# Optimization experiments

Measured on AMD Instinct MI355X. Metric: run time of the kernel, lower is better.

The kernel has to match this reference:

```python
"""Two-layer interleaved hybrid decoder trunk (causal).

Layer 0: gated linear attention (GLA, chunked, low-rank data-dependent key-dim decay).
Layer 1: sliding-window grouped-query softmax attention (window 128) with learned
         per-head attention sinks, computed over banded 128-query blocks, NoPE.
Each layer: x <- LN(alpha*x + mixer(x)); x <- LN(alpha*x + sqReLU-MLP(x));
            x <- x + sigmoid(x Wg + bg) * (p[i] Wp)   (per-layer input embedding).

Inputs:  x (BATCH, SEQ, D_MODEL) float32, p (DEPTH, BATCH, SEQ, 256) float32, weights.
Output:  (BATCH, SEQ, D_MODEL).
"""
import jax, jax.numpy as jnp
from jax import lax

D_MODEL = 1024
BATCH = 8
SEQ = 4096
DEPTH = 2

PLE_DIM = 256
N_MIXERS = 2
N_GLA_LAYERS = (DEPTH + 1) // 2
N_SWA_LAYERS = DEPTH // 2

GLA_HEADS = 4
GLA_DK = D_MODEL // 2 // GLA_HEADS
GLA_DV = D_MODEL // GLA_HEADS
GLA_LOWRANK = 16
GLA_TAU = 16.0
GLA_CHUNK = 64
GLA_IN_COLS = 2 * GLA_HEADS * GLA_DK + 2 * GLA_HEADS * GLA_DV + GLA_LOWRANK

SWA_HEAD_DIM = 64
SWA_Q_HEADS = D_MODEL // SWA_HEAD_DIM
SWA_KV_HEADS = 4
SWA_WINDOW = 128
SWA_BLOCK = 128
SWA_IN_COLS = (SWA_Q_HEADS + 2 * SWA_KV_HEADS) * SWA_HEAD_DIM

D_FF = 4 * D_MODEL

DEEPNORM_ALPHA = (2.0 * DEPTH) ** 0.25
DEEPNORM_BETA = (8.0 * DEPTH) ** -0.25
LN_EPS = 1e-5
RMS_EPS = 1e-5


def layer_norm(x, g, b):
    xf = x.astype(jnp.float32)
    mu = jnp.mean(xf, axis=-1, keepdims=True)
    var = jnp.mean(jnp.square(xf - mu), axis=-1, keepdims=True)
    return ((xf - mu) * lax.rsqrt(var + LN_EPS) * g.astype(jnp.float32) + b.astype(jnp.float32)).astype(x.dtype)


def gla_mixer(x, w_in, w_gk_up, b_gk, norm_g, w_out):
    '''Gated linear attention: S_t = diag(a_t) S_{t-1} + k_t v_t^T, o_t = q_t S_t.'''
    B, S, _ = x.shape
    H, DK, DV, C = GLA_HEADS, GLA_DK, GLA_DV, GLA_CHUNK
    nc = S // C
    f32 = jnp.float32
    proj = x @ w_in
    q, k, v, r, gk_low = jnp.split(
        proj, [H * DK, 2 * H * DK, 2 * H * DK + H * DV, 2 * H * DK + 2 * H * DV], axis=-1)
    log_a = jax.nn.log_sigmoid((gk_low @ w_gk_up + b_gk).astype(f32)) / GLA_TAU

    def to_chunks(t, d):
        return t.astype(f32).reshape(B, nc, C, H, d).transpose(1, 0, 3, 2, 4)

    qc = to_chunks(q, DK) * (DK ** -0.5)
    kc = to_chunks(k, DK)
    vc = to_chunks(v, DV)
    gc = to_chunks(log_a, DK)
    causal = jnp.tril(jnp.ones((C, C), dtype=bool))[:, :, None]

    def step(state, inp):
        qb, kb, vb, gb = inp
        bcum = jnp.cumsum(gb, axis=2)
        b_last = bcum[:, :, -1:, :]
        o_inter = jnp.einsum('bhcd,bhde->bhce', qb * jnp.exp(bcum), state)
        diff = bcum[:, :, :, None, :] - bcum[:, :, None, :, :]
        decay = jnp.exp(jnp.where(causal, diff, -jnp.inf))
        attn = jnp.einsum('bhid,bhjd,bhijd->bhij', qb, kb, decay)
        o = o_inter + jnp.einsum('bhij,bhje->bhie', attn, vb)
        new_state = jnp.exp(b_last[:, :, 0, :])[..., None] * state + jnp.einsum(
            'bhcd,bhce->bhde', kb * jnp.exp(b_last - bcum), vb)
        return new_state, o

    state0 = jnp.zeros((B, H, DK, DV), f32)
    _, oc = lax.scan(step, state0, (qc, kc, vc, gc))
    o = oc.transpose(1, 0, 3, 2, 4).reshape(B, S, H, DV)
    o = o * lax.rsqrt(jnp.mean(o * o, axis=-1, keepdims=True) + RMS_EPS) * norm_g.astype(f32)
    o = o.reshape(B, S, H * DV) * jax.nn.silu(r.astype(f32))
    return o.astype(x.dtype) @ w_out


def swa_mixer(x, w_qkv, b_qkv, sinks, w_out, b_out):
    '''Causal sliding-window GQA with per-head sink logits, banded 128-query blocks.'''
    B, S, _ = x.shape
    Hq, Hkv, hd, BLK = SWA_Q_HEADS, SWA_KV_HEADS, SWA_HEAD_DIM, SWA_BLOCK
    G = Hq // Hkv
    nb = S // BLK
    f32 = jnp.float32
    qkv = x @ w_qkv + b_qkv
    q, k, v = jnp.split(qkv, [Hq * hd, (Hq + Hkv) * hd], axis=-1)
    q = q.astype(f32).reshape(B, nb, BLK, Hkv, G, hd)
    k = k.astype(f32).reshape(B, nb, BLK, Hkv, hd)
    v = v.astype(f32).reshape(B, nb, BLK, Hkv, hd)
    pad = ((0, 0), (1, 0), (0, 0), (0, 0), (0, 0))
    k_band = jnp.concatenate([jnp.pad(k, pad)[:, :-1], k], axis=2)
    v_band = jnp.concatenate([jnp.pad(v, pad)[:, :-1], v], axis=2)
    scores = jnp.einsum('bnqhgd,bnjhd->bnhgqj', q, k_band) * (hd ** -0.5)
    qi = jnp.arange(BLK)[:, None]
    jj = jnp.arange(2 * BLK)[None, :]
    rel = jj - BLK - qi
    valid = (rel <= 0) & (rel > -SWA_WINDOW)
    scores = jnp.where(valid, scores, -jnp.inf)
    sink = sinks.astype(f32).reshape(Hkv, G)[None, None, :, :, None, None]
    m = jnp.maximum(jnp.max(scores, axis=-1, keepdims=True), sink)
    pr = jnp.exp(scores - m)
    denom = jnp.sum(pr, axis=-1, keepdims=True) + jnp.exp(sink - m)
    out = jnp.einsum('bnhgqj,bnjhd->bnqhgd', pr / denom, v_band)
    out = out.reshape(B, S, Hq * hd).astype(x.dtype)
    return out @ w_out + b_out


def sqrelu_mlp(x, w_up, w_down):
    h = jax.nn.relu(x @ w_up)
    return (h * h) @ w_down


def setup_inputs(seed: int = 0) -> dict:
    key = jax.random.key(seed)
    ks = jax.random.split(key, 22)
    nrm = jax.random.normal
    f32 = jnp.float32
    D = D_MODEL
    x = nrm(ks[0], (BATCH, SEQ, D), f32)
    p = nrm(ks[1], (DEPTH, BATCH, SEQ, PLE_DIM), f32)
    gla_w_in = nrm(ks[2], (N_GLA_LAYERS, D, GLA_IN_COLS), f32) * D ** -0.5
    gla_w_gk_up = nrm(ks[3], (N_GLA_LAYERS, GLA_LOWRANK, GLA_HEADS * GLA_DK), f32) * GLA_LOWRANK ** -0.5
    gla_b_gk = 0.1 * nrm(ks[4], (N_GLA_LAYERS, GLA_HEADS * GLA_DK), f32)
    gla_norm_g = 1.0 + 0.02 * nrm(ks[5], (N_GLA_LAYERS, GLA_DV), f32)
    gla_w_out = nrm(ks[6], (N_GLA_LAYERS, GLA_HEADS * GLA_DV, D), f32) * (GLA_HEADS * GLA_DV) ** -0.5 * DEEPNORM_BETA
    swa_w_qkv = nrm(ks[7], (N_SWA_LAYERS, D, SWA_IN_COLS), f32) * D ** -0.5
    swa_b_qkv = 0.02 * nrm(ks[8], (N_SWA_LAYERS, SWA_IN_COLS), f32)
    swa_sinks = 0.5 * nrm(ks[9], (N_SWA_LAYERS, SWA_Q_HEADS), f32)
    swa_w_out = nrm(ks[10], (N_SWA_LAYERS, SWA_Q_HEADS * SWA_HEAD_DIM, D), f32) * (SWA_Q_HEADS * SWA_HEAD_DIM) ** -0.5 * DEEPNORM_BETA
    swa_b_out = 0.02 * nrm(ks[11], (N_SWA_LAYERS, D), f32)
    mlp_w_up = nrm(ks[12], (DEPTH, D, D_FF), f32) * D ** -0.5
    mlp_w_down = nrm(ks[13], (DEPTH, D_FF, D), f32) * D_FF ** -0.5 * DEEPNORM_BETA
    ln1_g = 1.0 + 0.02 * nrm(ks[14], (DEPTH, D), f32)
    ln1_b = 0.02 * nrm(ks[15], (DEPTH, D), f32)
    ln2_g = 1.0 + 0.02 * nrm(ks[16], (DEPTH, D), f32)
    ln2_b = 0.02 * nrm(ks[17], (DEPTH, D), f32)
    ple_w_proj = nrm(ks[18], (DEPTH, PLE_DIM, D), f32) * PLE_DIM ** -0.5
    ple_w_gate = nrm(ks[19], (DEPTH, D, D), f32) * D ** -0.5
    ple_b_gate = 0.02 * nrm(ks[20], (DEPTH, D), f32)
    return {'x': x, 'p': p,
            'gla_w_in': gla_w_in, 'gla_w_gk_up': gla_w_gk_up, 'gla_b_gk': gla_b_gk,
            'gla_norm_g': gla_norm_g, 'gla_w_out': gla_w_out,
            'swa_w_qkv': swa_w_qkv, 'swa_b_qkv': swa_b_qkv, 'swa_sinks': swa_sinks,
            'swa_w_out': swa_w_out, 'swa_b_out': swa_b_out,
            'mlp_w_up': mlp_w_up, 'mlp_w_down': mlp_w_down,
            'ln1_g': ln1_g, 'ln1_b': ln1_b, 'ln2_g': ln2_g, 'ln2_b': ln2_b,
            'ple_w_proj': ple_w_proj, 'ple_w_gate': ple_w_gate, 'ple_b_gate': ple_b_gate}


def reference(x, p, gla_w_in, gla_w_gk_up, gla_b_gk, gla_norm_g, gla_w_out,
              swa_w_qkv, swa_b_qkv, swa_sinks, swa_w_out, swa_b_out,
              mlp_w_up, mlp_w_down, ln1_g, ln1_b, ln2_g, ln2_b,
              ple_w_proj, ple_w_gate, ple_b_gate):
    h = x
    for i in range(DEPTH):
        j = i // N_MIXERS
        if i % N_MIXERS == 0:
            mix = gla_mixer(h, gla_w_in[j], gla_w_gk_up[j], gla_b_gk[j], gla_norm_g[j], gla_w_out[j])
        else:
            mix = swa_mixer(h, swa_w_qkv[j], swa_b_qkv[j], swa_sinks[j], swa_w_out[j], swa_b_out[j])
        h = layer_norm(DEEPNORM_ALPHA * h + mix, ln1_g[i], ln1_b[i])
        h = layer_norm(DEEPNORM_ALPHA * h + sqrelu_mlp(h, mlp_w_up[i], mlp_w_down[i]), ln2_g[i], ln2_b[i])
        gate = jax.nn.sigmoid(h @ ple_w_gate[i] + ple_b_gate[i])
        h = h + gate * (p[i] @ ple_w_proj[i])
    return h
```

## Files before the change

### kernel.hip

```cpp
#include <hip/hip_runtime.h>
#include <hip/hip_cooperative_groups.h>
#include <cstdio>
#include <cstdint>
namespace cg = cooperative_groups;
namespace pg8 {
#define PG8_LAS __attribute__((address_space(3)))
typedef unsigned short bf16_t;
typedef short bf16x8 __attribute__((ext_vector_type(8)));
typedef float f32x4 __attribute__((ext_vector_type(4)));
typedef unsigned u32x4 __attribute__((ext_vector_type(4)));
constexpr int BM = 256, BK = 64, HALF = 128, HTB = HALF * BK * 2  , STAGE_BYTES = 8 * HTB, NXCD = 8, WGM = 8;

__host__ __device__ __forceinline__ int lds_byte(int r, int c) { const int st = (r >> 4) * 2 + (c >> 5), rr = r & 15, cc = c & 31, ob = rr * 64 + cc * 2; return st * 1024 + (ob ^ (((ob >> 9) & 1) << 5)); }
__host__ __device__ __forceinline__ void stage_rc(int b, int& R, int& C) { const int st = b / 1024, sb = b % 1024, swz = sb ^ (((sb >> 9) & 1) << 5); R = (st >> 1) * 16 + swz / 64; C = (st & 1) * 32 + (swz % 64) / 2; }
__host__ __device__ __forceinline__ int perm32(int rho) { const int n = rho >> 4, i = rho & 15; return 8 * (i >> 2) + 4 * n + (i & 3); }

struct Unit { int pm, pn; };
struct Gemm { const bf16_t* A; const bf16_t* Bt; int M, N, K, lda, ldb; };

struct StaticOrder {
    int nM, nN, nwg, G, c;
    __host__ __device__ void init(int M, int N, int G_, int c_) { nM = M / BM; nN = N / BM; nwg = nM * nN; G = G_; c = c_; }
    __host__ __device__ bool next(int i, Unit& u) const {
        const long L = (long)i * G + c; if (L >= nwg) return false;
// ... 350 lines not shown
    const int kb = item / nblk, nb = item % nblk, k0 = 64 * kb, n0 = 32 * nb;
    { const int r8 = lane >> 3, c4 = lane & 7;
      f32x4 v[8];
#pragma unroll
      for (int it = 0; it < 8; ++it) v[it] = *(const f32x4*)(W + (size_t)(k0 + 8 * it + r8) * ldw + n0 + 4 * c4);
#pragma unroll
      for (int it = 0; it < 8; ++it) { LAS float* d = scr + (8 * it + r8) * 33 + 4 * c4; d[0] = v[it][0]; d[1] = v[it][1]; d[2] = v[it][2]; d[3] = v[it][3]; } }
    asm volatile("s_waitcnt lgkmcnt(0)" ::: "memory");
    const int c = lane & 7;
    float gk[8], bk[8];
    if (FOLD) {
#pragma unroll
        for (int i = 0; i < 8; ++i) { gk[i] = gv[k0 + 8 * c + i]; bk[i] = bv[k0 + 8 * c + i]; }
    }
#pragma unroll
    for (int j = 0; j < 4; ++j) { const int n = (lane >> 3) + 8 * j; const LAS float* sp = scr + (8 * c) * 33 + n;
        float v[8];
#pragma unroll
        for (int i = 0; i < 8; ++i) v[i] = sp[i * 33];
        float bwv = 0.f;
        if (FOLD) {
#pragma unroll
            for (int i = 0; i < 8; ++i) { bwv += bk[i] * v[i]; v[i] *= gk[i]; }
        }
        u32x4 o; o.x = pk2(v[0], v[1]); o.y = pk2(v[2], v[3]); o.z = pk2(v[4], v[5]); o.w = pk2(v[6], v[7]);
        *(u32x4*)(WT + (size_t)(n0 + n) * K + k0 + 8 * c) = o;
        if (FOLD) {
            float r[8]; pg8::unpack8(o, r); float cs = ((r[0] + r[1]) + (r[2] + r[3])) + ((r[4] + r[5]) + (r[6] + r[7]));
            cs += __shfl_xor(cs, 1); cs += __shfl_xor(cs, 2); cs += __shfl_xor(cs, 4);
            bwv += __shfl_xor(bwv, 1); bwv += __shfl_xor(bwv, 2); bwv += __shfl_xor(bwv, 4);
            if (c == 0) { const int N = 32 * nblk; csp[(size_t)kb * N + n0 + n] = cs; bwp[(size_t)kb * N + n0 + n] = bwv; }
        }
    }
    asm volatile("s_waitcnt lgkmcnt(0)" ::: "memory");
}
constexpr size_t VEC = 52 * MiB;
__device__ __host__ constexpr size_t CSP_UP(int l) { return VEC + (size_t)l * 512 * 1024; }
__device__ __host__ constexpr size_t CSP_G(int l) { return VEC + MiB + (size_t)l * 128 * 1024; }
__device__ __host__ constexpr size_t FIN(int l) { return VEC + MiB + 512 * 1024 + (size_t)l * 64 * 1024; }
__device__ __forceinline__ void fold_finalize(const Params& P, int gtid, int gthreads) {
    for (int idx = gtid; idx < 2 * 5120; idx += gthreads) {
        const int l = idx / 5120, r = idx % 5120;
        float* fin = (float*)(P.ws + FIN(l));
        if (r < 4096) { const float* cp = (const float*)(P.ws + CSP_UP(l)); const float* bp = cp + 16 * 4096; float cs = 0.f, bw = 0.f;
#pragma unroll
            for (int kb = 0; kb < 16; ++kb) { cs += cp[kb * 4096 + r]; bw += bp[kb * 4096 + r]; }
            fin[r] = cs; fin[4096 + r] = bw; }
        else { const int n = r - 4096; const float* cp = (const float*)(P.ws + CSP_G(l)); const float* bp = cp + 16 * 1024; float cs = 0.f, bw = 0.f;
#pragma unroll
            for (int kb = 0; kb < 16; ++kb) { cs += cp[kb * 1024 + n]; bw += bp[kb * 1024 + n]; }
            fin[8192 + n] = cs; fin[9216 + n] = bw + P.in[20][l * D + n]; }
    }
}
__device__ __forceinline__ void p0_prologue(const Ctx& F, const Params& P) {
    LAS float* scr = (LAS float*)(F.lds + F.wave * 16384);
    const int gw = blockIdx.x * NWAVES + F.wave, NGW = gridDim.x * NWAVES;
    unsigned char* ws = P.ws;
    constexpr int I_IN = 16 * 96, I_SQ = 16 * 32, I_QKV = 16 * 48, I_UP = 16 * 128, I_DN = 64 * 32, I_PP = 4 * 32;
    constexpr int NITEMS = I_IN + 2 * I_SQ + I_QKV + 2 * I_UP + 2 * I_DN + 2 * I_SQ + 2 * I_PP;
    for (int it = gw; it < NITEMS; it += NGW) {
        int r = it;
        if (r < I_IN) { transpose_item<false>(P.in[2], GLA_COLS, 96, D, (bf16*)(ws + W_IN_T), scr, r, F.lane); continue; } r -= I_IN;
        if (r < I_SQ) { transpose_item<false>(P.in[6], D, 32, D, (bf16*)(ws + W_GOUT_T), scr, r, F.lane); continue; } r -= I_SQ;
        if (r < I_SQ) { transpose_item<false>(P.in[10], D, 32, D, (bf16*)(ws + W_SOUT_T), scr, r, F.lane); continue; } r -= I_SQ;
        if (r < I_QKV) { transpose_item<false>(P.in[7], QKV_LD, 48, D, (bf16*)(ws + W_QKV_T), scr, r, F.lane); continue; } r -= I_QKV;
        if (r < 2 * I_UP) { const int l = r / I_UP; transpose_item<true>(P.in[12] + (size_t)l * D * FF, FF, 128, D, (bf16*)(ws + W_UP_T + (size_t)l * W_LSTRIDE), scr, r % I_UP, F.lane, P.in[14] + l * D, P.in[15] + l * D, (float*)(ws + CSP_UP(l)), (float*)(ws + CSP_UP(l)) + 16 * 4096); continue; } r -= 2 * I_UP;
        if (r < 2 * I_DN) { const int l = r / I_DN; transpose_item<false>(P.in[13] + (size_t)l * D * FF, D, 32, FF, (bf16*)(ws + W_DN_T + (size_t)l * W_LSTRIDE), scr, r % I_DN, F.lane); continue; } r -= 2 * I_DN;
        if (r < 2 * I_SQ) { const int l = r / I_SQ; transpose_item<true>(P.in[19] + (size_t)l * D * D, D, 32, D, (bf16*)(ws + W_GATE_T + (size_t)l * W_LSTRIDE), scr, r % I_SQ, F.lane, P.in[16] + l * D, P.in[17] + l * D, (float*)(ws + CSP_G(l)), (float*)(ws + CSP_G(l)) + 16 * 1024); continue; } r -= 2 * I_SQ;
        { const int l = r / I_PP; transpose_item<false>(P.in[18] + (size_t)l * PLE * D, D, 32, PLE, (bf16*)(ws + W_PP_T + (size_t)l * W_LSTRIDE), scr, r % I_PP, F.lane); }
    }
    const int gtid = blockIdx.x * NTHREADS + F.tid, gthreads = gridDim.x * NTHREADS;
    {
        LAS float* wg = (LAS float*)F.lds;
        __syncthreads();
        for (int i = F.tid; i < 4096; i += NTHREADS) { const int k = i >> 2, c4 = i & 3, pos = (k & 3) * 256 + (k >> 2); *(LAS f32x4*)(wg + pos * 20 + 4 * c4) = *(const f32x4*)(P.in[2] + (size_t)k * GLA_COLS + 3072 + 4 * c4); }
        __syncthreads();
        const float* x = P.in[0]; bf16* xb = (bf16*)(ws + R0); float* GK = (float*)(ws + R2_GK);
        const int lane = F.lane;
#pragma unroll 1
        for (int r0 = gw * 4; r0 < M; r0 += NGW * 4) {
            f32x4 acc[16];
#pragma unroll
            for (int i = 0; i < 16; ++i) acc[i] = (f32x4){0.f, 0.f, 0.f, 0.f};
#pragma unroll 1
            for (int j = 0; j < 4; ++j) {
                float xs[4][4];
#pragma unroll
                for (int rr = 0; rr < 4; ++rr) { const f32x4 v = *(const f32x4*)(x + (size_t)(r0 + rr) * D + 256 * j + 4 * lane);
                    u32x2 o; o.x = pk2(v[0], v[1]); o.y = pk2(v[2], v[3]); *(u32x2*)(xb + (size_t)(r0 + rr) * D + 256 * j + 4 * lane) = o;
                    xs[rr][0] = v[0]; xs[rr][1] = v[1]; xs[rr][2] = v[2]; xs[rr][3] = v[3]; }
#pragma unroll
                for (int i = 0; i < 4; ++i) { const LAS float* wp = wg + (i * 256 + 64 * j + lane) * 20;
                    const f32x4 w0 = *(const LAS f32x4*)(wp), w1 = *(const LAS f32x4*)(wp + 4), w2 = *(const LAS f32x4*)(wp + 8), w3 = *(const LAS f32x4*)(wp + 12);
#pragma unroll
                    for (int rr = 0; rr < 4; ++rr) { const float xv = xs[rr][i]; acc[rr * 4 + 0] += w0 * xv; acc[rr * 4 + 1] += w1 * xv; acc[rr * 4 + 2] += w2 * xv; acc[rr * 4 + 3] += w3 * xv; } }
            }
            float a[64];
#pragma unroll
            for (int i = 0; i < 16; ++i) { a[4 * i] = acc[i][0]; a[4 * i + 1] = acc[i][1]; a[4 * i + 2] = acc[i][2]; a[4 * i + 3] = acc[i][3]; }
#define TR_STEP(n) do { const bool hi_ = (lane & (n)) != 0; _Pragma("unroll") for (int i = 0; i < (n); ++i) { const float send = hi_ ? a[i] : a[i + (n)], keep = hi_ ? a[i + (n)] : a[i]; a[i] = keep + __shfl_xor(send, (n)); } } while (0)
            TR_STEP(32); TR_STEP(16); TR_STEP(8); TR_STEP(4); TR_STEP(2); TR_STEP(1);
#undef TR_STEP
            GK[(size_t)r0 * 16 + lane] = a[0];
        }
    }
}

__device__ __forceinline__ void gla_prep_unit(const Ctx& F, const Params& P, int b, int c, int h, size_t pgrp) {
    LAS float* gk_s = (LAS float*)(F.lds);
    LAS float* part = (LAS float*)(F.lds + 4096);
    const int tid = F.tid, d = tid & 127, g = tid >> 7;
    bf16* PROJ = (bf16*)(P.ws + R2); const float* GK = (const float*)(P.ws + R2_GK);
    float* BL = (float*)(P.ws + R0_BL);
    const float* wup = P.in[3]; const float* bgk = P.in[4];
    const int u = (b * 64 + c) * 4 + h;
    const size_t m0 = (size_t)b * SEQ + (size_t)c * 64;
    if (tid < 256) ((LAS f32x4*)gk_s)[tid] = *(const f32x4*)(GK + m0 * 16 + (size_t)tid * 4);
    bf16* qp = PROJ + (m0 + 16 * g) * PROJ_LD + h * 128 + d; bf16* kp = qp + 512;
    { const f32x4 a = *(const f32x4*)(P.in[1] + pgrp * 8), a2 = *(const f32x4*)(P.in[1] + pgrp * 8 + 4);
      u32x4 o; o.x = pk2(a[0], a[1]); o.y = pk2(a[2], a[3]); o.z = pk2(a2[0], a2[1]); o.w = pk2(a2[2], a2[3]); *(u32x4*)((bf16*)P.out + pgrp * 8) = o; }
    unsigned short qraw[16], kraw[16];
#pragma unroll
    for (int tt = 0; tt < 16; ++tt) { qraw[tt] = qp[(size_t)tt * PROJ_LD]; kraw[tt] = kp[(size_t)tt * PROJ_LD]; }
    float w[16];
#pragma unroll
    for (int r = 0; r < 16; ++r) w[r] = wup[r * 512 + h * 128 + d];
    const float bias = bgk[h * 128 + d];
    LBAR();
    float cs[16]; float run = 0.f;
#pragma unroll
    for (int tt = 0; tt < 16; ++tt) {
        const int t = 16 * g + tt; float z = bias;
#pragma unroll
        for (int r4 = 0; r4 < 4; ++r4) { const f32x4 a = ((const LAS f32x4*)gk_s)[t * 4 + r4]; z += a[0] * w[4 * r4] + a[1] * w[4 * r4 + 1] + a[2] * w[4 * r4 + 2] + a[3] * w[4 * r4 + 3]; }
        const float ls = fminf(z, 0.f) - __logf(1.0f + __expf(-fabsf(z)));
        run += ls * (1.0f / 16.0f); cs[tt] = run;
    }
    part[g * 128 + d] = run;
    LBAR();
    float off = 0.f, tot = 0.f;
#pragma unroll
    for (int gg = 0; gg < 4; ++gg) { const float pv = part[gg * 128 + d]; tot += pv; if (gg < g) off += pv; }
#pragma unroll
    for (int tt = 0; tt < 16; ++tt) {
        const float bc = cs[tt] + off;
        const float qv = bf2f(qraw[tt]), kv = bf2f(kraw[tt]);
        const float e1 = __expf(bc), e2 = __expf(-bc);
        qp[(size_t)tt * PROJ_LD] = (bf16)(pk2(qv * 0.08838834764831845f * e1, 0.f) & 0xffffu);
        kp[(size_t)tt * PROJ_LD] = (bf16)(pk2(kv * e2, 0.f) & 0xffffu);
    }
    if (g == 0) BL[(size_t)u * 128 + d] = tot;
    LBAR();
}

typedef short v4i16_t __attribute__((ext_vector_type(4)));
__device__ __forceinline__ s16x4 ldtr(const LAS unsigned char* p) { return __builtin_bit_cast(s16x4, __builtin_amdgcn_ds_read_tr16_b64_v4i16((LAS v4i16_t*)p)); }
constexpr int GS_Q = 0, GS_K = 17408, GS_V = 34816, GS_ATT = 68608, GS_RS = 77824, GS_RSTD = 79872, GS_BL = 80128;
constexpr size_t R0_SLOC = R1, R0_GSEG = R1 + 40 * MiB;
template <bool FULL>
__device__ __forceinline__ void gla_scan_pass(const Ctx& F, const Params& P) {
    LAS unsigned char* L = F.lds;
    const int tid = F.tid, lane = F.lane, w = F.wave, l15 = lane & 15, quad = lane >> 4;
    bf16* PROJ = (bf16*)(P.ws + R2);
    const float* BL = (const float*)(P.ws + R0_BL);
    float* SLOC = (float*)(P.ws + R0_SLOC); float* GSEG = (float*)(P.ws + R0_GSEG);
    const float* norm_g = P.in[5];
    for (int item = blockIdx.x; item < BATCH * 4 * 8; item += gridDim.x) {
        const int seg = item & 7, bh = item >> 3, b = bh >> 2, h = bh & 3;
        if (!FULL) {
#pragma unroll 1
            for (int cc = 0; cc < 8; ++cc) gla_prep_unit(F, P, b, seg * 8 + cc, h, ((size_t)(item * 8 + cc)) * 512 + tid);
            asm volatile("s_waitcnt vmcnt(0)" ::: "memory"); __builtin_amdgcn_s_barrier();
            __builtin_amdgcn_fence(__ATOMIC_ACQUIRE, "agent"); asm volatile("s_waitcnt vmcnt(0)" ::: "memory");
            __builtin_amdgcn_s_barrier(); asm volatile("" ::: "memory");
            if (seg == 7) continue;
        }
        f32x4 S[8][2];
#pragma unroll
        for (int dt = 0; dt < 8; ++dt) { S[dt][0] = (f32x4){0.f, 0.f, 0.f, 0.f}; S[dt][1] = (f32x4){0.f, 0.f, 0.f, 0.f}; }
        if (FULL) {
#pragma unroll 1
            for (int j = 0; j < seg; ++j) {
                const float* gj = GSEG + (size_t)(bh * 8 + j) * 128 + 4 * quad; const f32x4* sl = (const f32x4*)(SLOC + (size_t)(bh * 8 + j) * 32768) + tid;
#pragma unroll
                for (int dt = 0; dt < 8; ++dt) { const f32x4 gg = *(const f32x4*)(gj + 16 * dt);
                    f32x4 dec; dec[0] = __expf(gg[0]); dec[1] = __expf(gg[1]); dec[2] = __expf(gg[2]); dec[3] = __expf(gg[3]);
                    S[dt][0] = S[dt][0] * dec + sl[(dt * 2 + 0) * 512]; S[dt][1] = S[dt][1] * dec + sl[(dt * 2 + 1) * 512]; }
            }
        }
        float gsum = 0.f;
        u32x4 pq[2], pk[2], pv[4]; float pbl = 0.f;
#define GS_LOADC(cidx) do { const int u_ = (b * 64 + (cidx)) * 4 + h; const size_t m_ = (size_t)b * SEQ + (size_t)(cidx) * 64; int tl_ = tid; asm volatile("" : "+v"(tl_)); \
            _Pragma("unroll") for (int i = 0; i < 2; ++i) { const int idx = tl_ + 512 * i, row = idx >> 4, pc = idx & 15; const bf16* src = PROJ + (m_ + row) * PROJ_LD + h * 128 + pc * 8; \
                if (FULL) pq[i] = *(const u32x4*)(src); pk[i] = *(const u32x4*)(src + 512); } \
            _Pragma("unroll") for (int i = 0; i < 4; ++i) { const int idx = tl_ + 512 * i, row = idx >> 5, pc = idx & 31; pv[i] = *(const u32x4*)(PROJ + (m_ + row) * PROJ_LD + 1024 + h * 256 + pc * 8); } \
            if (tl_ < 128) pbl = BL[(size_t)u_ * 128 + tl_]; } while (0)
        GS_LOADC(seg * 8);
#pragma unroll 1
        for (int cc = 0; cc < 8; ++cc) {
            const int c = seg * 8 + cc;
            const size_t m0 = (size_t)b * SEQ + (size_t)c * 64;
#pragma unroll
            for (int i = 0; i < 2; ++i) { const int idx = tid + 512 * i, row = idx >> 4, pc = idx & 15;
                if (FULL) *(LAS u32x4*)(L + GS_Q + row * 272 + pc * 16) = pq[i];
                *(LAS u32x4*)(L + GS_K + row * 272 + pc * 16) = pk[i]; }
#pragma unroll
            for (int i = 0; i < 4; ++i) { const int idx = tid + 512 * i, row = idx >> 5, pc = idx & 31; *(LAS u32x4*)(L + GS_V + row * 528 + pc * 16) = pv[i]; }
            if (tid < 128) { ((LAS float*)(L + GS_BL))[tid] = pbl; gsum += pbl; }
            LBAR();
            if (cc < 7) GS_LOADC(c + 1);
#define GS_VF(dst) do { _Pragma("unroll") for (int s2 = 0; s2 < 2; ++s2) _Pragma("unroll") for (int et = 0; et < 2; ++et) { \
                const LAS unsigned char* a_ = L + GS_V + (32 * s2 + 8 * quad + (l15 >> 2)) * 528 + (32 * w + 16 * et) * 2 + 8 * (l15 & 3); \
                const s16x4 lo_ = ldtr(a_), hi_ = ldtr(a_ + 4 * 528); dst[s2][et] = __builtin_shufflevector(lo_, hi_, 0, 1, 2, 3, 4, 5, 6, 7); } } while (0)
            f32x4 o[4][2];
            if (FULL) {
                { const int it = w >> 1;
#pragma unroll
                  for (int x = 0; x < 2; ++x) { const int jt = 2 * (w & 1) + x; f32x4 a = (f32x4){0.f, 0.f, 0.f, 0.f};
                      if (jt <= it) {
#pragma unroll
                          for (int ks = 0; ks < 4; ++ks) { const bf16x8 kf = lds16(L + GS_K + (16 * jt + l15) * 272 + ks * 64 + quad * 16), qf = lds16(L + GS_Q + (16 * it + l15) * 272 + ks * 64 + quad * 16);
                              a = MFMA16(kf, qf, a); }
                          const int ii = 16 * it + l15, j0 = 16 * jt + 4 * quad;
#pragma unroll
                          for (int j = 0; j < 4; ++j) if (j0 + j > ii) a[j] = 0.f;
                      }
                      u32x2 ww; ww.x = pk2(a[0], a[1]); ww.y = pk2(a[2], a[3]);
                      *(LAS u32x2*)(L + GS_ATT + (16 * it + l15) * 144 + (16 * jt + 4 * quad) * 2) = ww; } }
                LBAR();
#pragma unroll
                for (int it = 0; it < 4; ++it) { o[it][0] = (f32x4){0.f, 0.f, 0.f, 0.f}; o[it][1] = (f32x4){0.f, 0.f, 0.f, 0.f}; }
#pragma unroll
                for (int s2 = 0; s2 < 4; ++s2) {
                    bf16x8 sf[2]; sf[0] = pack8(S[2 * s2][0], S[2 * s2 + 1][0]); sf[1] = pack8(S[2 * s2][1], S[2 * s2 + 1][1]);
#pragma unroll
                    for (int it = 0; it < 4; ++it) { const LAS unsigned char* qb = L + GS_Q + (16 * it + l15) * 272 + (32 * s2 + 4 * quad) * 2;
                        const bf16x8 qf = lds8x2(qb, qb + 32);
                        o[it][0] = MFMA16(sf[0], qf, o[it][0]); o[it][1] = MFMA16(sf[1], qf, o[it][1]); }
                }
                { bf16x8 vf[2][2]; GS_VF(vf);
#pragma unroll
                  for (int s2 = 0; s2 < 2; ++s2)
#pragma unroll
                    for (int it = 0; it < 4; ++it) { const bf16x8 af = lds16(L + GS_ATT + (16 * it + l15) * 144 + s2 * 64 + quad * 16);
                        o[it][0] = MFMA16(vf[s2][0], af, o[it][0]); o[it][1] = MFMA16(vf[s2][1], af, o[it][1]); } }
            }
            bf16x8 vf[2][2]; GS_VF(vf);
#pragma unroll
            for (int dt = 0; dt < 8; ++dt) {
                const f32x4 bl = *(const LAS f32x4*)(L + GS_BL + (16 * dt + 4 * quad) * 4);
                f32x4 dec; dec[0] = __expf(bl[0]); dec[1] = __expf(bl[1]); dec[2] = __expf(bl[2]); dec[3] = __expf(bl[3]);
#pragma unroll
                for (int s2 = 0; s2 < 2; ++s2) {
                    const LAS unsigned char* ka = L + GS_K + (32 * s2 + 8 * quad + (l15 >> 2)) * 272 + (16 * dt) * 2 + 8 * (l15 & 3);
                    const s16x4 klo = ldtr(ka), khi = ldtr(ka + 4 * 272); const bf16x8 kf = __builtin_shufflevector(klo, khi, 0, 1, 2, 3, 4, 5, 6, 7);
                    S[dt][0] = MFMA16(kf, vf[s2][0], S[dt][0]); S[dt][1] = MFMA16(kf, vf[s2][1], S[dt][1]); }
                S[dt][0] = S[dt][0] * dec; S[dt][1] = S[dt][1] * dec;
            }
            u32x2 rw[4][2];
            if (FULL) {
#pragma unroll
                for (int it = 0; it < 4; ++it)
#pragma unroll
                    for (int et = 0; et < 2; ++et) rw[it][et] = *(const u32x2*)(PROJ + (m0 + 16 * it + l15) * PROJ_LD + 2048 + h * 256 + 32 * w + 16 * et + 4 * quad);
#pragma unroll
                for (int it = 0; it < 4; ++it) { float ss = 0.f;
#pragma unroll
                    for (int et = 0; et < 2; ++et) ss += (o[it][et][0] * o[it][et][0] + o[it][et][1] * o[it][et][1]) + (o[it][et][2] * o[it][et][2] + o[it][et][3] * o[it][et][3]);
                    ss += __shfl_xor(ss, 16); ss += __shfl_xor(ss, 32);
                    if (quad == 0) ((LAS float*)(L + GS_RS))[w * 64 + 16 * it + l15] = ss; }
            }
            LBAR();
            if (FULL) {
                if (tid < 64) { float t = 0.f;
#pragma unroll
                    for (int ww = 0; ww < 8; ++ww) t += ((const LAS float*)(L + GS_RS))[ww * 64 + tid];
                    ((LAS float*)(L + GS_RSTD))[tid] = 1.0f / sqrtf(t * (1.0f / 256.0f) + RMS_EPS); }
                LBAR();
#pragma unroll
                for (int it = 0; it < 4; ++it) { const float rs = ((const LAS float*)(L + GS_RSTD))[16 * it + l15];
#pragma unroll
                    for (int et = 0; et < 2; ++et) { const int e0 = 32 * w + 16 * et + 4 * quad;
                        bf16* wp = PROJ + (m0 + 16 * it + l15) * PROJ_LD + 2048 + h * 256 + e0;
                        const u32x2 r2 = rw[it][et]; const f32x4 gg = *(const f32x4*)(norm_g + e0);
                        float rv[4]; rv[0] = __uint_as_float(r2.x << 16); rv[1] = __uint_as_float(r2.x & 0xffff0000u); rv[2] = __uint_as_float(r2.y << 16); rv[3] = __uint_as_float(r2.y & 0xffff0000u);
                        float ov[4];
#pragma unroll
                        for (int j = 0; j < 4; ++j) ov[j] = o[it][et][j] * rs * gg[j] * (rv[j] * __builtin_amdgcn_rcpf(1.0f + __expf(-rv[j])));
                        u32x2 ow; ow.x = pk2(ov[0], ov[1]); ow.y = pk2(ov[2], ov[3]); *(u32x2*)wp = ow; } }
            }
        }
#undef GS_LOADC
#undef GS_VF
        if (!FULL) {
            f32x4* sl = (f32x4*)(SLOC + (size_t)(bh * 8 + seg) * 32768) + tid;
#pragma unroll
            for (int dt = 0; dt < 8; ++dt) { sl[(dt * 2 + 0) * 512] = S[dt][0]; sl[(dt * 2 + 1) * 512] = S[dt][1]; }
            if (tid < 128) GSEG[(size_t)(bh * 8 + seg) * 128 + tid] = gsum;
        }
        LBAR();
    }
}

constexpr int SW_K = 0, SW_V = 36864;
__device__ __forceinline__ void swa_phase(const Ctx& F, const Params& P) {
    LAS unsigned char* L = F.lds;
    const int tid = F.tid, lane = F.lane, w = F.wave, l15 = lane & 15, quad = lane >> 4;
    const bf16* QKV = (const bf16*)(P.ws + R2_QKV); bf16* AO = (bf16*)(P.ws + R0);
    const float* sinks = P.in[9];
    constexpr int NU = BATCH * 32 * 4;
    u32x4 kv[4], vv[4];
#define SW_LOAD(uu) do { const int kvh_ = (uu) & 3, n_ = ((uu) >> 2) & 31, b_ = (uu) >> 7; const long mb_ = (long)b_ * SEQ + (long)n_ * 128; \
        _Pragma("unroll") for (int i = 0; i < 4; ++i) { const int idx = tid + 512 * i, jj = idx >> 3, pc = idx & 7; \
            kv[i] = (u32x4){0u, 0u, 0u, 0u}; vv[i] = (u32x4){0u, 0u, 0u, 0u}; \
            if (n_ > 0 || jj >= 128) { const bf16* src = QKV + (size_t)(mb_ - 128 + jj) * QKV_LD + 1024 + kvh_ * 64 + pc * 8; kv[i] = *(const u32x4*)(src); vv[i] = *(const u32x4*)(src + 256); } } } while (0)
#define SW_QBASE(uu) (QKV + (size_t)((long)((uu) >> 7) * SEQ + (long)(((uu) >> 2) & 31) * 128 + 64 * (w & 1) + l15) * QKV_LD + (((uu) & 3) * 4 + (w >> 1)) * 64 + quad * 8)
    bf16x8 qc0 = (bf16x8){0, 0, 0, 0, 0, 0, 0, 0}, qc1 = qc0;
    if ((int)blockIdx.x < NU) { SW_LOAD((int)blockIdx.x); const bf16* q0p = SW_QBASE((int)blockIdx.x); qc0 = *(const bf16x8*)(q0p); qc1 = *(const bf16x8*)(q0p + 32); }
    for (int u = blockIdx.x; u < NU; u += gridDim.x) {
        const int kvh = u & 3, n = (u >> 2) & 31, b = u >> 7;
        const long mb = (long)b * SEQ + (long)n * 128;
        const int g = w >> 1, hq = kvh * 4 + g;
        const int un = (u + (int)gridDim.x < NU) ? u + (int)gridDim.x : u;
        const bf16* qbase = SW_QBASE(u);
        const bf16* qnext = SW_QBASE(un);
#pragma unroll
        for (int i = 0; i < 2; ++i) { const size_t pg = (size_t)u * 1024 + tid + 512 * i; const float* src = P.in[1] + (size_t)M * PLE + pg * 8;
            const f32x4 a = *(const f32x4*)(src), a2 = *(const f32x4*)(src + 4);
            u32x4 o; o.x = pk2(a[0], a[1]); o.y = pk2(a[2], a[3]); o.z = pk2(a2[0], a2[1]); o.w = pk2(a2[2], a2[3]); *(u32x4*)((bf16*)(P.ws + PB1_OFF) + pg * 8) = o; }
        LBAR();
#pragma unroll
        for (int i = 0; i < 4; ++i) { const int idx = tid + 512 * i, jj = idx >> 3, pc = idx & 7;
            *(LAS u32x4*)(L + SW_K + jj * 144 + pc * 16) = kv[i]; *(LAS u32x4*)(L + SW_V + jj * 144 + pc * 16) = vv[i]; }
        LBAR();
        if (un != u) SW_LOAD(un);
        const float sink = sinks[hq];
#pragma unroll 1
        for (int qt = 0; qt < 4; ++qt) {
            const int q0 = 64 * (w & 1) + 16 * qt, kt0 = q0 >> 4, qi = q0 + l15;
            const bf16* qn = (qt < 3) ? qbase + (size_t)(16 * (qt + 1)) * QKV_LD : qnext;
            const bf16x8 qn0 = *(const bf16x8*)(qn), qn1 = *(const bf16x8*)(qn + 32);
            f32x4 sc[9];
#pragma unroll
            for (int t = 0; t < 9; ++t) { const LAS unsigned char* kb = L + SW_K + (16 * (kt0 + t) + l15) * 144 + quad * 16;
                f32x4 a = (f32x4){0.f, 0.f, 0.f, 0.f}; a = MFMA16(lds16(kb), qc0, a); a = MFMA16(lds16(kb + 64), qc1, a); sc[t] = a; }
            constexpr float C2 = 0.125f * 1.4426950408889634f;
            const float sink2 = sink * 1.4426950408889634f;
#pragma unroll
            for (int j = 0; j < 4; ++j) { if (!(4 * quad + j > l15)) sc[0][j] = -INFINITY; if (!(4 * quad + j <= l15)) sc[8][j] = -INFINITY; }
            float mraw = -INFINITY;
#pragma unroll
            for (int t = 0; t < 9; ++t)
#pragma unroll
                for (int j = 0; j < 4; ++j) mraw = fmaxf(mraw, sc[t][j]);
            mraw = fmaxf(mraw, __shfl_xor(mraw, 16)); mraw = fmaxf(mraw, __shfl_xor(mraw, 32));
            const float m2 = fmaxf(mraw * C2, sink2);
            float den = 0.f;
#pragma unroll
            for (int t = 0; t < 9; ++t)
#pragma unroll
                for (int j = 0; j < 4; ++j) { const float p = __builtin_amdgcn_exp2f(sc[t][j] * C2 - m2); sc[t][j] = p; den += p; }
            den += __shfl_xor(den, 16); den += __shfl_xor(den, 32);
            den += __builtin_amdgcn_exp2f(sink2 - m2);
            const float rden = __builtin_amdgcn_rcpf(den);
            f32x4 ot[4];
#pragma unroll
            for (int dt = 0; dt < 4; ++dt) ot[dt] = (f32x4){0.f, 0.f, 0.f, 0.f};
#pragma unroll
            for (int s2 = 0; s2 < 5; ++s2) {
                const f32x4 z4 = (f32x4){0.f, 0.f, 0.f, 0.f};
                const bf16x8 pf = pack8(sc[2 * s2], (s2 < 4) ? sc[(2 * s2 + 1 < 9) ? 2 * s2 + 1 : 8] : z4);
                const int ka = 16 * (kt0 + 2 * s2), kb2 = (s2 < 4) ? ka + 16 : ka;
#pragma unroll
                for (int dt = 0; dt < 4; ++dt) { const LAS unsigned char* vb = L + SW_V + (4 * quad + (l15 >> 2)) * 144 + 32 * dt + 8 * (l15 & 3);
                    const s16x4 lo = ldtr(vb + ka * 144), hi = ldtr(vb + kb2 * 144);
                    const bf16x8 vf = __builtin_shufflevector(lo, hi, 0, 1, 2, 3, 4, 5, 6, 7);
                    ot[dt] = MFMA16(vf, pf, ot[dt]); }
            }
            bf16* op = AO + (size_t)(mb + qi) * D + hq * 64 + 4 * quad;
#pragma unroll
            for (int dt = 0; dt < 4; ++dt) { u32x2 ow; ow.x = pk2(ot[dt][0] * rden, ot[dt][1] * rden); ow.y = pk2(ot[dt][2] * rden, ot[dt][3] * rden); *(u32x2*)(op + 16 * dt) = ow; }
            qc0 = qn0; qc1 = qn1;
        }
    }
    LBAR();
#undef SW_LOAD
#undef SW_QBASE
}

#define XB_TMO      128
#define XB_XCNT(j)  (256  + 64 * (j))
#define XB_XSUB(j)  (1280 + 64 * (j))
#define XB_XGEN(j)  (2304 + 64 * (j))
#define XB_TOP      3328
#define XB_TOPGEN   3392
#define XCD_BAR_WORDS 3456
#define XB_SPIN_CAP (1u << 18)

__device__ __forceinline__ unsigned xb_ld(unsigned* p)              { return __hip_atomic_load(p, __ATOMIC_RELAXED, __HIP_MEMORY_SCOPE_AGENT); }
__device__ __forceinline__ unsigned xb_add(unsigned* p, unsigned v) { return __hip_atomic_fetch_add(p, v, __ATOMIC_RELAXED, __HIP_MEMORY_SCOPE_AGENT); }
__device__ __forceinline__ unsigned xb_xcc_id() { return (unsigned)__builtin_amdgcn_s_getreg((3 << 11) | 20) & 0xFu; }
#define XB_SPIN(cond, bar) do { unsigned _sp = 0; while (cond) { __builtin_amdgcn_s_sleep(1); \
    if ((++_sp & 255u) == 0u) { if (xb_ld(&(bar)[XB_TMO])) break; if (_sp > XB_SPIN_CAP) { atomicAdd(&(bar)[XB_TMO], 1u); break; } } } } while (0)

struct XcdBarrier {
    unsigned* bar; unsigned x;
    volatile LAS unsigned* st;
};

__device__ __forceinline__ XcdBarrier xcd_barrier_post(unsigned* bar, volatile LAS unsigned* st) {
    XcdBarrier b; b.bar = bar; b.x = xb_xcc_id(); b.st = st;
    if (threadIdx.x == 0) (void)xb_add(&bar[XB_XCNT(b.x)], 1u);
    return b;
}
__device__ __forceinline__ void xcd_barrier_complete(unsigned* bar, unsigned x, unsigned& nloc, unsigned& nx) {
    const unsigned G = gridDim.x * gridDim.y * gridDim.z;
    unsigned sum, cnt, mine, sp = 0u;
    for (;;) {
        sum = 0u; cnt = 0u; mine = 0u;
#pragma unroll
        for (unsigned j = 0; j < 16; ++j) { const unsigned c = xb_ld(&bar[XB_XCNT(j)]); sum += c; cnt += (c > 0u) ? 1u : 0u; mine = (j == x) ? c : mine; }
        if (sum == G) break;
        __builtin_amdgcn_s_sleep(1);
        if ((++sp & 255u) == 0u) { if (xb_ld(&bar[XB_TMO])) break; if (sp > XB_SPIN_CAP) { atomicAdd(&bar[XB_TMO], 1u); break; } }
    }
    nloc = mine > 0u ? mine : 1u; nx = cnt > 0u ? cnt : 1u;
}

__device__ __forceinline__ void xcd_barrier(const XcdBarrier& b) {
    asm volatile("s_waitcnt vmcnt(0)" ::: "memory");
    __syncthreads();
    if (threadIdx.x == 0) {
        unsigned* bar = b.bar;
        __builtin_amdgcn_s_waitcnt(0);
        unsigned nloc = b.st[0], nx = b.st[1];
        if (nloc == 0u) { xcd_barrier_complete(bar, b.x, nloc, nx); b.st[0] = nloc; b.st[1] = nx; }
        const unsigned old = xb_add(&bar[XB_XSUB(b.x)], 1u);
        const unsigned gen = old / nloc;
        if (old + 1u == (gen + 1u) * nloc) {
            __builtin_amdgcn_fence(__ATOMIC_RELEASE, "agent");
            asm volatile("s_waitcnt vmcnt(0)" ::: "memory");
            const unsigned og = xb_add(&bar[XB_TOP], 1u);
            const unsigned tg = og / nx;
            if (og + 1u == (tg + 1u) * nx) xb_add(&bar[XB_TOPGEN], 1u);
            else XB_SPIN(xb_ld(&bar[XB_TOPGEN]) == tg, bar);
            __builtin_amdgcn_fence(__ATOMIC_ACQUIRE, "agent");
            xb_add(&bar[XB_XGEN(b.x)], 1u);
            asm volatile("s_waitcnt vmcnt(0)" ::: "memory");
        } else {
            XB_SPIN(xb_ld(&bar[XB_XGEN(b.x)]) == gen, bar);
            __builtin_amdgcn_fence(__ATOMIC_ACQUIRE, "agent");
            asm volatile("s_waitcnt vmcnt(0)" ::: "memory");
        }
    }
    __syncthreads();
}

__global__ void __launch_bounds__(NTHREADS, 2) mega_fwd(Params P) {
    extern __shared__ __attribute__((aligned(16))) unsigned char lds_raw[];
    cg::grid_group grid = cg::this_grid();
    Ctx F; F.lds = (LAS unsigned char*)lds_raw;
#define GSYNC() do { XcdBarrier b2_ = bar; unsigned long long bp_ = (unsigned long long)b2_.bar; unsigned bx_ = __builtin_amdgcn_readfirstlane(b2_.x); asm volatile("" : "+s"(bp_), "+s"(bx_)); b2_.bar = (unsigned*)bp_; b2_.x = bx_; xcd_barrier(b2_); } while (0)
#define REFRESH() do { int t_ = threadIdx.x; asm volatile("" : "+v"(t_)); F.tid = t_; F.lane = t_ & 63; F.wave = __builtin_amdgcn_readfirstlane(t_ >> 6); } while (0)
    REFRESH();
    unsigned char* ws = P.ws;
    const int G = gridDim.x, cid = blockIdx.x;
    volatile LAS unsigned* MISC = (volatile LAS unsigned*)(F.lds + 131072 + 320);
    if (threadIdx.x < 32) MISC[threadIdx.x] = 0u;
    __syncthreads();
    if (cid == 0) for (int i = threadIdx.x; i < XCD_BAR_WORDS; i += NTHREADS) __hip_atomic_store((unsigned*)(ws) + 1024 + i, 0u, __ATOMIC_RELAXED, __HIP_MEMORY_SCOPE_AGENT);
    grid.sync();
    XcdBarrier bar = xcd_barrier_post((unsigned*)(ws) + 1024, MISC + 8);
    bf16* A16 = (bf16*)(ws + R0); bf16* U16 = (bf16*)(ws + R2);
    bf16* Y1B = (bf16*)(ws + R1); bf16* Y2B = (bf16*)(ws + R1 + 64 * MiB); bf16* H3B = (bf16*)(ws + R2_H3B);
    float* ST1 = (float*)(ws + 504 * MiB); float* ST2 = (float*)(ws + 508 * MiB);
    LAS float* SX = (LAS float*)(F.lds + 131072 + 1024);

    p0_prologue(F, P);
    GSYNC();
    {
        pg8::Gemm g{A16, (const bf16*)(ws + W_IN_T), M, PROJ_LD, opq(D), D, D}; pg8::StaticOrder S; S.init(M, PROJ_LD, G, cid);
        pg8::EpiBf16 E{U16, PROJ_LD, nullptr, 1 << 30, nullptr};
        pg8::gemm_phase<pg8::EpiBf16, pg8::StaticOrder, true, true>(F.lds, g, S, E, SX);
    }
    GSYNC();
    REFRESH(); gla_scan_pass<false>(F, P);
    fold_finalize(P, cid * NTHREADS + F.tid, G * NTHREADS);
    GSYNC();
    REFRESH(); gla_scan_pass<true>(F, P);
    GSYNC();
#pragma unroll 1
    for (int layer = 0; layer < 2; ++layer) {
        const float* fin = (const float*)(ws + FIN(0)) + (size_t)layer * (64 * 1024 / 4);
        if (layer == 1) {
            {
                pg8::Gemm g{H3B, (const bf16*)(ws + W_QKV_T), M, QKV_LD, opq(D), D, D}; pg8::StaticOrder S; S.init(M, QKV_LD, G, cid);
                pg8::EpiBf16 E{(bf16*)(ws + R2_QKV), QKV_LD, P.in[8], 1 << 30, nullptr};
                pg8::gemm_phase<pg8::EpiBf16, pg8::StaticOrder, true, true>(F.lds, g, S, E, SX);
            }
            GSYNC();
            REFRESH(); swa_phase(F, P);
            GSYNC();
        }
        {
            const bf16* A = layer == 0 ? (const bf16*)(ws + R2) + 2048 : (const bf16*)A16;
            pg8::Gemm g{A, (const bf16*)(ws + (layer == 0 ? W_GOUT_T : W_SOUT_T)), M, D, opq(D), layer == 0 ? PROJ_LD : D, D}; pg8::StaticOrder S; S.init(M, D, G, cid);
            pg8::EpiY<false> E{layer == 0 ? (const void*)A16 : (const void*)H3B, 1, layer == 0 ? nullptr : P.in[11], nullptr, nullptr, nullptr, Y1B, ST1, ALPHA};
            pg8::gemm_phase<pg8::EpiY<false>, pg8::StaticOrder, true, true>(F.lds, g, S, E, SX);
        }
        GSYNC();
        {
            pg8::Gemm g{Y1B, (const bf16*)(ws + W_UP_T + (size_t)layer * W_LSTRIDE), M, FF, opq(D), D, D}; pg8::StaticOrder S; S.init(M, FF, G, cid);
            pg8::EpiUpLN E{ST1, fin, fin + 4096, U16, FF};
            pg8::gemm_phase<pg8::EpiUpLN, pg8::StaticOrder, true, true>(F.lds, g, S, E, SX);
        }
        GSYNC();
        {
            pg8::Gemm g{U16, (const bf16*)(ws + W_DN_T + (size_t)layer * W_LSTRIDE), M, D, opq(FF), FF, FF}; pg8::StaticOrder S; S.init(M, D, G, cid);
            pg8::EpiY<true> E{(const void*)Y1B, 1, nullptr, P.in[14] + layer * D, P.in[15] + layer * D, ST1, Y2B, ST2, ALPHA};
            pg8::gemm_phase<pg8::EpiY<true>, pg8::StaticOrder, true, true>(F.lds, g, S, E, SX);
        }
        GSYNC();
        {
            int kpp = opq(PLE); pg8::Gemm g{layer == 0 ? (const bf16*)P.out : (const bf16*)(ws + PB1_OFF), (const bf16*)(ws + W_PP_T + (size_t)layer * W_LSTRIDE), M, D, kpp, kpp, kpp}; pg8::StaticOrder S; S.init(M, D, G, cid);
            pg8::EpiPP E{(bf16*)(ws + R2_PP), D};
            pg8::gemm_phase<pg8::EpiPP, pg8::StaticOrder, true, true>(F.lds, g, S, E, SX);
        }
        __syncthreads();
        {
            pg8::Gemm g{Y2B, (const bf16*)(ws + W_GATE_T + (size_t)layer * W_LSTRIDE), M, D, opq(D), D, D}; pg8::StaticOrder S; S.init(M, D, G, cid);
            pg8::EpiGateLN E{ST2, Y2B, (const bf16*)(ws + R2_PP), fin + 8192, fin + 9216, P.in[16] + layer * D, P.in[17] + layer * D, P.out, layer == 0 ? H3B : nullptr};
            pg8::gemm_phase<pg8::EpiGateLN, pg8::StaticOrder, true, true>(F.lds, g, S, E, SX);
        }
        if (layer == 0) GSYNC();
    }
}

extern "C" void kernel_launch(void* const* d_in, const int* in_sizes, int n_in, void* d_out, int out_size, void* d_ws, size_t ws_size, hipStream_t stream) {
    static int grid = 0;
    if (grid == 0) {
        if (n_in != 21 || in_sizes[0] != M * D || out_size != M * D || ws_size < WS_END) { fprintf(stderr, "kernel_launch: unexpected shapes (n_in %d, in0 %d, out %d, ws %zu)\n", n_in, n_in > 0 ? in_sizes[0] : -1, out_size, ws_size); grid = -1; return; }
        int dev = 0, cus = 0, per_cu = 0;
        hipGetDevice(&dev); hipDeviceGetAttribute(&cus, hipDeviceAttributeMultiprocessorCount, dev);
        if (hipFuncSetAttribute((const void*)mega_fwd, hipFuncAttributeMaxDynamicSharedMemorySize, LDS_BYTES) != hipSuccess) { fprintf(stderr, "kernel_launch: hipFuncSetAttribute failed\n"); grid = -1; return; }
        if (hipOccupancyMaxActiveBlocksPerMultiprocessor(&per_cu, (const void*)mega_fwd, NTHREADS, LDS_BYTES) != hipSuccess || per_cu < 1) { fprintf(stderr, "kernel_launch: occupancy query says %d\n", per_cu); (void)hipGetLastError(); per_cu = 1; }
        grid = cus * 1;
        if (grid <= 0) grid = 256;
    }
    if (grid < 0) return;
    Params p{};
    for (int i = 0; i < 21; ++i) p.in[i] = (const float*)d_in[i];
    p.out = (float*)d_out; p.ws = (unsigned char*)d_ws;
    void* args[] = {&p};
    hipError_t e = hipLaunchCooperativeKernel((const void*)mega_fwd, dim3(grid), dim3(NTHREADS), args, LDS_BYTES, stream);
    if (e != hipSuccess) fprintf(stderr, "cooperative launch failed: %s (grid %d)\n", hipGetErrorString(e), grid);
}
```

Baseline: 2.012 ms.

## Add specialized GLA first-pass kernel with prefetched chunk loads and in-place gated q/k

Replaces the generic first scan pass of the GLA layer with a dedicated routine. It computes decay cumulative sums per chunk, rescales q and k in place, and accumulates per-segment local states with MFMA. The next chunk's V and gate data are prefetched into registers while the current chunk is processed, and the last segment skips the state accumulation. The goal is to overlap global loads with compute and avoid work the first pass does not need, at the cost of a duplicated code path that must stay consistent with the existing second pass.

```diff
diff --git a/kernel.hip b/kernel.hip
--- a/kernel.hip
+++ b/kernel.hip
@@ -676,6 +676,104 @@
     }
 }
 
+__device__ __forceinline__ void gla_pass_a(const Ctx& F, const Params& P) {
+    LAS unsigned char* L = F.lds;
+    LAS float* gk_s = (LAS float*)(L);
+    LAS float* part = (LAS float*)(L + 4096);
+    const int tid = F.tid, lane = F.lane, w = F.wave, l15 = lane & 15, quad = lane >> 4, d = tid & 127, g = tid >> 7;
+    bf16* PROJ = (bf16*)(P.ws + R2); const float* GK = (const float*)(P.ws + R2_GK);
+    float* BL = (float*)(P.ws + R0_BL); float* SLOC = (float*)(P.ws + R0_SLOC); float* GSEG = (float*)(P.ws + R0_GSEG);
+    for (int item = blockIdx.x; item < BATCH * 4 * 8; item += gridDim.x) {
+        const int seg = item & 7, bh = item >> 3, b = bh >> 2, h = bh & 3;
+        float wv[16];
+#pragma unroll
+        for (int r = 0; r < 16; ++r) wv[r] = P.in[3][r * 512 + h * 128 + d];
+        const float bias = P.in[4][h * 128 + d];
+        f32x4 S[8][2];
+#pragma unroll
+        for (int dt = 0; dt < 8; ++dt) { S[dt][0] = (f32x4){0.f, 0.f, 0.f, 0.f}; S[dt][1] = (f32x4){0.f, 0.f, 0.f, 0.f}; }
+        float gsum = 0.f;
+        u32x4 pv[4]; f32x4 gkn = (f32x4){0.f, 0.f, 0.f, 0.f};
+#define PA_LOAD(cidx) do { const size_t m_ = (size_t)b * SEQ + (size_t)(cidx) * 64; int tl_ = tid; asm volatile("" : "+v"(tl_)); \
+            _Pragma("unroll") for (int i = 0; i < 4; ++i) { const int idx = tl_ + 512 * i, row = idx >> 5, pc = idx & 31; pv[i] = *(const u32x4*)(PROJ + (m_ + row) * PROJ_LD + 1024 + h * 256 + pc * 8); } \
+            if (tl_ < 256) gkn = *(const f32x4*)(GK + m_ * 16 + (size_t)tl_ * 4); } while (0)
+        PA_LOAD(seg * 8);
+#pragma unroll 1
+        for (int cc = 0; cc < 8; ++cc) {
+            const int c = seg * 8 + cc, u = (b * 64 + c) * 4 + h;
+            const size_t m0 = (size_t)b * SEQ + (size_t)c * 64;
+            if (tid < 256) ((LAS f32x4*)gk_s)[tid] = gkn;
+#pragma unroll
+            for (int i = 0; i < 4; ++i) { const int idx = tid + 512 * i, row = idx >> 5, pc = idx & 31; *(LAS u32x4*)(L + GS_V + row * 528 + pc * 16) = pv[i]; }
+            bf16* qp = PROJ + (m0 + 16 * g) * PROJ_LD + h * 128 + d; bf16* kp = qp + 512;
+            unsigned qk[16];
+            { const bf16* rp = qp;
+#pragma unroll
+              for (int tt = 0; tt < 16; ++tt) { qk[tt] = (unsigned)rp[0] | ((unsigned)rp[512] << 16); rp += PROJ_LD; asm volatile("" : "+v"(rp)); } }
+            { const size_t pgrp = ((size_t)(item * 8 + cc)) * 512 + tid;
+              const f32x4 a = *(const f32x4*)(P.in[1] + pgrp * 8), a2 = *(const f32x4*)(P.in[1] + pgrp * 8 + 4);
+              u32x4 o; o.x = pk2(a[0], a[1]); o.y = pk2(a[2], a[3]); o.z = pk2(a2[0], a2[1]); o.w = pk2(a2[2], a2[3]); *(u32x4*)((bf16*)P.out + pgrp * 8) = o; }
+            LBAR();
+            float cs[16]; float run = 0.f;
+#pragma unroll
+            for (int tt = 0; tt < 16; ++tt) {
+                const int t = 16 * g + tt; float z = bias;
+#pragma unroll
+                for (int r4 = 0; r4 < 4; ++r4) { const f32x4 a = ((const LAS f32x4*)gk_s)[t * 4 + r4]; z += a[0] * wv[4 * r4] + a[1] * wv[4 * r4 + 1] + a[2] * wv[4 * r4 + 2] + a[3] * wv[4 * r4 + 3]; }
+                const float ls = fminf(z, 0.f) - __logf(1.0f + __expf(-fabsf(z)));
+                run += ls * (1.0f / 16.0f); cs[tt] = run;
+                if ((tt & 1) == 1) asm volatile("" ::: "memory");
+            }
+            part[g * 128 + d] = run;
+            LBAR();
+            if (cc < 7) PA_LOAD(c + 1);
+            float off = 0.f, tot = 0.f;
+#pragma unroll
+            for (int gg = 0; gg < 4; ++gg) { const float pvv = part[gg * 128 + d]; tot += pvv; if (gg < g) off += pvv; }
+            bf16* wq = qp;
+#pragma unroll
+            for (int tt = 0; tt < 16; ++tt) {
+                const float bc = cs[tt] + off;
+                const float qv = __uint_as_float(qk[tt] << 16), kv = __uint_as_float(qk[tt] & 0xffff0000u);
+                const float e1 = __expf(bc), e2 = __expf(-bc);
+                wq[0] = (bf16)(pk2(qv * 0.08838834764831845f * e1, 0.f) & 0xffffu);
+                const bf16 kt = (bf16)(pk2(kv * e2, 0.f) & 0xffffu);
+                wq[512] = kt; wq += PROJ_LD; asm volatile("" : "+v"(wq));
+                *(LAS bf16*)(L + GS_K + (16 * g + tt) * 272 + d * 2) = kt;
+            }
+            if (g == 0) { BL[(size_t)u * 128 + d] = tot; ((LAS float*)(L + GS_BL))[d] = tot; gsum += tot; }
+            LBAR();
+            if (seg < 7) {
+                bf16x8 vf[2][2];
+#pragma unroll
+                for (int s2 = 0; s2 < 2; ++s2)
+#pragma unroll
+                    for (int et = 0; et < 2; ++et) { const LAS unsigned char* a_ = L + GS_V + (32 * s2 + 8 * quad + (l15 >> 2)) * 528 + (32 * w + 16 * et) * 2 + 8 * (l15 & 3);
+                        const s16x4 lo_ = ldtr(a_), hi_ = ldtr(a_ + 4 * 528); vf[s2][et] = __builtin_shufflevector(lo_, hi_, 0, 1, 2, 3, 4, 5, 6, 7); }
+#pragma unroll
+                for (int dt = 0; dt < 8; ++dt) {
+                    const f32x4 bl = *(const LAS f32x4*)(L + GS_BL + (16 * dt + 4 * quad) * 4);
+                    f32x4 dec; dec[0] = __expf(bl[0]); dec[1] = __expf(bl[1]); dec[2] = __expf(bl[2]); dec[3] = __expf(bl[3]);
+#pragma unroll
+                    for (int s2 = 0; s2 < 2; ++s2) {
+                        const LAS unsigned char* ka = L + GS_K + (32 * s2 + 8 * quad + (l15 >> 2)) * 272 + (16 * dt) * 2 + 8 * (l15 & 3);
+                        const s16x4 klo = ldtr(ka), khi = ldtr(ka + 4 * 272); const bf16x8 kf = __builtin_shufflevector(klo, khi, 0, 1, 2, 3, 4, 5, 6, 7);
+                        S[dt][0] = MFMA16(kf, vf[s2][0], S[dt][0]); S[dt][1] = MFMA16(kf, vf[s2][1], S[dt][1]); }
+                    S[dt][0] = S[dt][0] * dec; S[dt][1] = S[dt][1] * dec;
+                }
+            }
+            LBAR();
+        }
+#undef PA_LOAD
+        if (seg < 7) {
+            f32x4* sl = (f32x4*)(SLOC + (size_t)(bh * 8 + seg) * 32768) + tid;
+#pragma unroll
+            for (int dt = 0; dt < 8; ++dt) { sl[(dt * 2 + 0) * 512] = S[dt][0]; sl[(dt * 2 + 1) * 512] = S[dt][1]; }
+            if (tid < 128) GSEG[(size_t)(bh * 8 + seg) * 128 + tid] = gsum;
+        }
+    }
+}
+
 constexpr int SW_K = 0, SW_V = 36864;
 __device__ __forceinline__ void swa_phase(const Ctx& F, const Params& P) {
     LAS unsigned char* L = F.lds;
@@ -858,7 +956,7 @@
         pg8::gemm_phase<pg8::EpiBf16, pg8::StaticOrder, true, true>(F.lds, g, S, E, SX);
     }
     GSYNC();
-    REFRESH(); gla_scan_pass<false>(F, P);
+    REFRESH(); gla_pass_a(F, P);
     fold_finalize(P, cid * NTHREADS + F.tid, G * NTHREADS);
     GSYNC();
     REFRESH(); gla_scan_pass<true>(F, P);
```

After: 2.002 ms. About the same (-0.5%).
